# Optimization experiments

Measured on AMD Instinct MI355X. Metric: run time of the kernel, lower is better.

Reference implementation:

```python
"""Two layers of a bidirectional hybrid encoder trunk.

Each layer (sandwich RMSNorm + adaLN shift/scale/gate from conditioning c around every sub-layer):
  1. half-step SwiGLU FFN (macaron, residual weight 1/2)
  2. parallel token mixing on one shared normalised input h:
       one combined input projection -> [q | k | v | fourier group]
       branch A: differential attention (8 heads, two softmax maps per head, learned lambda,
                 rotary theta=10000 on full head dim, per-head RMSNorm, (1 - lambda_init) scale)
       branch B: FNet mixing: Re(2-D DFT over (positions, group channels)) for 8 channel groups
       each branch projected to D_MODEL, merged by per-channel sigmoid gates computed from h,
       then one output projection
  3. half-step SwiGLU FFN (macaron, residual weight 1/2)
Inputs:  x (BATCH, SEQ, D_MODEL) float32, c (BATCH, D_MODEL) float32, per-layer parameters stacked on a
         leading DEPTH axis.
Output:  (BATCH, SEQ, D_MODEL).
"""
import math
import jax, jax.numpy as jnp
from jax import lax

D_MODEL = 2048
BATCH = 1
SEQ = 16384
DEPTH = 2

N_DIFF_HEADS = 8
DIFF_HEAD_DIM = 64
DIFF_V_DIM = 2 * DIFF_HEAD_DIM
ATTN_WIDTH = N_DIFF_HEADS * 2 * DIFF_HEAD_DIM
N_FNET_GROUPS = 8
FNET_GROUP_DIM = 128
FNET_WIDTH = N_FNET_GROUPS * FNET_GROUP_DIM
IN_PROJ_WIDTH = 3 * ATTN_WIDTH + FNET_WIDTH
N_BRANCHES = 2
D_FF = 5632
N_SUBLAYERS = 3
N_MOD = 3
ROPE_THETA = 10000.0
Q_BLOCK = 128
NORM_EPS = 1e-6
SUBLN_EPS = 1e-5
LAMBDA_STD = 0.1
MACARON_WEIGHT = 0.5


def rms_norm(x, g, eps=NORM_EPS):
    xf = x.astype(jnp.float32)
    y = xf * lax.rsqrt(jnp.mean(xf * xf, axis=-1, keepdims=True) + eps)
    return (y * g.astype(jnp.float32)).astype(x.dtype)


def modulate(xn, shift, scale):
    return xn * (1.0 + scale[:, None, :]) + shift[:, None, :]


def rope_tables(seq, dim):
    pos = jnp.arange(seq, dtype=jnp.float32)
    inv_freq = ROPE_THETA ** (-jnp.arange(0, dim, 2, dtype=jnp.float32) / dim)
    ang = pos[:, None] * inv_freq[None, :]
    return jnp.cos(ang), jnp.sin(ang)


def apply_rope(t, cos, sin):
    half = t.shape[-1] // 2
    tf = t.astype(jnp.float32)
    t1, t2 = tf[..., :half], tf[..., half:]
    c = cos[None, :, None, None, :]
    s = sin[None, :, None, None, :]
    out = jnp.concatenate([t1 * c - t2 * s, t2 * c + t1 * s], axis=-1)
    return out.astype(t.dtype)


def swiglu(h, w_in, w_out):
    gu = h @ w_in
    g, u = jnp.split(gu, 2, axis=-1)
    return (jax.nn.silu(g) * u) @ w_out


def diff_attention(q, k, v, lam, lambda_init, subln_g):
    b, s, h, _, dh = q.shape
    n_blocks = s // Q_BLOCK
    scale = dh ** -0.5
    qb = q.reshape(b, n_blocks, Q_BLOCK, h, 2, dh).transpose(1, 0, 2, 3, 4, 5)

    def block(q_blk):
        sc = jnp.einsum('bqhmd,bkhmd->bhmqk', q_blk, k,
                        preferred_element_type=jnp.float32) * scale
        p = jax.nn.softmax(sc, axis=-1)
        a = p[:, :, 0] - lam * p[:, :, 1]
        return jnp.einsum('bhqk,bkhe->bqhe', a.astype(v.dtype), v)

    o = lax.map(block, qb)
    o = o.transpose(1, 0, 2, 3, 4).reshape(b, s, h, 2 * dh)
    o = rms_norm(o, subln_g, SUBLN_EPS) * (1.0 - lambda_init)
    return o.reshape(b, s, h * 2 * dh)


def fourier_mix(u):
    b, s, _ = u.shape
    uf = u.astype(jnp.float32).reshape(b, s, N_FNET_GROUPS, FNET_GROUP_DIM)
    y = jnp.fft.fftn(uf, axes=(1, 3), norm="ortho").real
    return y.reshape(b, s, FNET_WIDTH).astype(u.dtype)


def setup_inputs(seed: int = 0) -> dict:
    key = jax.random.key(seed)
    ks = jax.random.split(key, 20)
    L, D, F = DEPTH, D_MODEL, D_FF
    nrm = lambda k, shape, fan_in, mult=1.0: jax.random.normal(k, shape, jnp.float32) * (mult * fan_in ** -0.5)
    return {
        "x": jax.random.normal(ks[0], (BATCH, SEQ, D), jnp.float32),
        "c": jax.random.normal(ks[1], (BATCH, D), jnp.float32),
        "ada_w": nrm(ks[2], (L, D, N_SUBLAYERS * N_MOD * D), D, 0.5),
        "ada_b": 0.01 * jax.random.normal(ks[3], (L, N_SUBLAYERS * N_MOD * D), jnp.float32),
        "pre_norm_g": 1.0 + 0.02 * jax.random.normal(ks[4], (L, N_SUBLAYERS, D), jnp.float32),
        "post_norm_g": 1.0 + 0.02 * jax.random.normal(ks[5], (L, N_SUBLAYERS, D), jnp.float32),
        "ffn1_w_in": nrm(ks[6], (L, D, 2 * F), D),
        "ffn1_w_out": nrm(ks[7], (L, F, D), F),
        "mix_w_in": nrm(ks[8], (L, D, IN_PROJ_WIDTH), D),
        "lambda_qk": LAMBDA_STD * jax.random.normal(ks[9], (L, 4, DIFF_HEAD_DIM), jnp.float32),
        "subln_g": 1.0 + 0.02 * jax.random.normal(ks[10], (L, DIFF_V_DIM), jnp.float32),
        "attn_proj": nrm(ks[11], (L, ATTN_WIDTH, D), ATTN_WIDTH),
        "fnet_proj": nrm(ks[12], (L, FNET_WIDTH, D), FNET_WIDTH),
        "branch_gate_w": nrm(ks[13], (L, D, N_BRANCHES * D), D),
        "branch_gate_b": 0.01 * jax.random.normal(ks[14], (L, N_BRANCHES * D), jnp.float32),
        "mix_w_out": nrm(ks[15], (L, D, D), D),
        "ffn2_w_in": nrm(ks[16], (L, D, 2 * F), D),
        "ffn2_w_out": nrm(ks[17], (L, F, D), F),
    }


def reference(x, c, ada_w, ada_b, pre_norm_g, post_norm_g, ffn1_w_in, ffn1_w_out, mix_w_in,
              lambda_qk, subln_g, attn_proj, fnet_proj, branch_gate_w, branch_gate_b, mix_w_out,
              ffn2_w_in, ffn2_w_out):
    b, s, d = x.shape
    cos, sin = rope_tables(s, DIFF_HEAD_DIM)
    c_act = jax.nn.silu(c)
    for l in range(DEPTH):
        lambda_init = 0.8 - 0.6 * math.exp(-0.3 * l)
        mod = (c_act @ ada_w[l] + ada_b[l]).reshape(b, N_SUBLAYERS, N_MOD, d)

        h = modulate(rms_norm(x, pre_norm_g[l, 0]), mod[:, 0, 0], mod[:, 0, 1])
        y = swiglu(h, ffn1_w_in[l], ffn1_w_out[l])
        x = x + MACARON_WEIGHT * mod[:, 0, 2][:, None, :] * rms_norm(y, post_norm_g[l, 0])

        h = modulate(rms_norm(x, pre_norm_g[l, 1]), mod[:, 1, 0], mod[:, 1, 1])
        z = h @ mix_w_in[l]
        q, k, v, u = jnp.split(z, [ATTN_WIDTH, 2 * ATTN_WIDTH, 3 * ATTN_WIDTH], axis=-1)
        q = apply_rope(q.reshape(b, s, N_DIFF_HEADS, 2, DIFF_HEAD_DIM), cos, sin)
        k = apply_rope(k.reshape(b, s, N_DIFF_HEADS, 2, DIFF_HEAD_DIM), cos, sin)
        v = v.reshape(b, s, N_DIFF_HEADS, DIFF_V_DIM)
        lq = lambda_qk[l].astype(jnp.float32)
        lam = jnp.exp(jnp.sum(lq[0] * lq[1])) - jnp.exp(jnp.sum(lq[2] * lq[3])) + lambda_init
        y_attn = diff_attention(q, k, v, lam, lambda_init, subln_g[l]) @ attn_proj[l]
        y_fnet = fourier_mix(u) @ fnet_proj[l]
        gates = jax.nn.sigmoid(h @ branch_gate_w[l] + branch_gate_b[l])
        g_attn, g_fnet = jnp.split(gates, 2, axis=-1)
        y = (g_attn * y_attn + g_fnet * y_fnet) @ mix_w_out[l]
        x = x + mod[:, 1, 2][:, None, :] * rms_norm(y, post_norm_g[l, 1])

        h = modulate(rms_norm(x, pre_norm_g[l, 2]), mod[:, 2, 0], mod[:, 2, 1])
        y = swiglu(h, ffn2_w_in[l], ffn2_w_out[l])
        x = x + MACARON_WEIGHT * mod[:, 2, 2][:, None, :] * rms_norm(y, post_norm_g[l, 2])
    return x
```

## Files before the change

kernel.hip:

```cpp
#include <hip/hip_runtime.h>
#include <hip/hip_bf16.h>
#include <cstdio>
#include <cstdint>
#include <cmath>
namespace pg8 {
#define PG8_LAS __attribute__((address_space(3)))
typedef unsigned short bf16_t;
typedef short bf16x8 __attribute__((ext_vector_type(8)));
typedef float f32x4 __attribute__((ext_vector_type(4)));
typedef unsigned u32x4 __attribute__((ext_vector_type(4)));
constexpr int BM = 256, BK = 64, HALF = 128, HTB = HALF * BK * 2  , STAGE_BYTES = 8 * HTB, NXCD = 8, WGM = 8;

__host__ __device__ __forceinline__ int lds_byte(int r, int c) { const int st = (r >> 4) * 2 + (c >> 5), rr = r & 15, cc = c & 31, ob = rr * 64 + cc * 2; return st * 1024 + (ob ^ (((ob >> 9) & 1) << 5)); }
__host__ __device__ __forceinline__ void stage_rc(int b, int& R, int& C) { const int st = b / 1024, sb = b % 1024, swz = sb ^ (((sb >> 9) & 1) << 5); R = (st >> 1) * 16 + swz / 64; C = (st & 1) * 32 + (swz % 64) / 2; }
__host__ __device__ __forceinline__ int perm32(int rho) { const int n = rho >> 4, i = rho & 15; return 8 * (i >> 2) + 4 * n + (i & 3); }

struct Unit { int pm, pn; };
struct Gemm { const bf16_t* A; const bf16_t* Bt; int M, N, K; };

struct StaticOrder {
    int nM, nN, nwg, G, c;
    __host__ __device__ void init(int M, int N, int G_, int c_) { nM = M / BM; nN = N / BM; nwg = nM * nN; G = G_; c = c_; }
    __host__ __device__ bool next(int i, Unit& u) const {
        const long L = (long)i * G + c; if (L >= nwg) return false;
// ... 190 lines not shown
            PG8_STAGE(PG8_SB(0, 1), b2 + hstep, voffB);
            PG8_WAIT_V(6); PG8_BAR; PG8_MMA(1, 1, At, B1); PG8_BAR;
            PG8_LDB(B0, 1, 0); PG8_SCHED; PG8_LDA(At, 1, 0); PG8_STAGE(PG8_SA(0, 1), a2 + hstep, voffA);
            PG8_WAIT_L(8); PG8_BAR; PG8_WAIT_L(0); PG8_MMA(0, 0, At, B0); PG8_BAR; PG8_SCHED;
            PG8_LDB(B1, 1, 1); PG8_STAGE(PG8_SB(1, 0), b3, voffB);
            PG8_BAR; PG8_WAIT_L(0); PG8_MMA(0, 1, At, B1); PG8_BAR;
            PG8_LDA(At, 1, 1); PG8_STAGE(PG8_SA(1, 0), a3, voffA);
            PG8_BAR; PG8_WAIT_L(0); PG8_MMA(1, 0, At, B0); PG8_BAR; PG8_SCHED;
            PG8_STAGE(PG8_SB(1, 1), b3 + hstep, voffB);
            PG8_WAIT_V(6); PG8_BAR; PG8_MMA(1, 1, At, B1); PG8_BAR;
            }
        }
        if constexpr (ALIGN_EPI) { if (wr == 0) PG8_BAR; }
        if constexpr (!Epi::AFTER_DRAIN) { E(acc, cur, wr, wc, fr, fq); S.done(cur); }
        if (!has_next) break;
#pragma unroll
        for (int a = 0; a < 2; ++a)
#pragma unroll
            for (int b = 0; b < 2; ++b)
#pragma unroll
                for (int m = 0; m < 4; ++m)
#pragma unroll
                    for (int n = 0; n < 2; ++n) acc[a][b][m][n] = (f32x4){0.f, 0.f, 0.f, 0.f};
        cur = nxt; cA = nA; cB = nB; ++ui;
        if constexpr (ALIGN_EPI) { if (wr == 1) PG8_BAR; }
    }
    PG8_WAIT_V(0);
    if constexpr (!ALIGN_EPI) { if (wr == 0) PG8_BAR; }
    PG8_BAR;
    if constexpr (Epi::AFTER_DRAIN) { E.fused(acc, cur, wr, wc, fr, fq, lds, wid, lane); S.done(cur); }
#undef PG8_SA
#undef PG8_SB
#undef PG8_STAGE
#undef PG8_LDA
#undef PG8_LDB
#undef PG8_MMA
#undef PG8_WAIT_V
#undef PG8_WAIT_L
#undef PG8_BAR
#undef PG8_SCHED
}
}
namespace dattn {
#define DA_LAS __attribute__((address_space(3)))
typedef unsigned short bf16_t;
using bf16x8 = __attribute__((ext_vector_type(8))) short;
using s16x4  = __attribute__((ext_vector_type(4))) short;
using f32x16 = __attribute__((ext_vector_type(16))) float;
using u32x4  = __attribute__((ext_vector_type(4))) unsigned;
constexpr int NW = 8, QBLK = 32, KVBLK = 64, PITCH = 1024, LDO = 2048;
constexpr float SCALE = 0.125f;
constexpr float THR = 8.f;
constexpr int SHM_V = KVBLK * 128 * 2, SHM_K = KVBLK * 64 * 2;
constexpr int OFF_V = 0, OFF_K = 2 * SHM_V, OFF_WS = 2 * SHM_V + 2 * SHM_K, LDS_BYTES = OFF_WS + NW * 64 * 4;
#define DA_KSWZ(row, colB) ((row) * 128 + ((colB) ^ ((((row) >> 1) & 7) << 4)))
#define DA_SBAR() __builtin_amdgcn_sched_barrier(0)
__device__ __forceinline__ int crow(int r, int hi) { return (r & 3) + 8 * (r >> 2) + 4 * hi; }
typedef float cvt_f32x2 __attribute__((ext_vector_type(2))); typedef __bf16 cvt_bf16x2 __attribute__((ext_vector_type(2)));
__device__ __forceinline__ unsigned cvtpk(float lo, float hi) { const cvt_f32x2 v = {lo, hi}; return __builtin_bit_cast(unsigned, __builtin_convertvector(v, cvt_bf16x2)); }
constexpr float THR2 = THR * 1.4426950408889634f;
template <bool FIRST>
__device__ __forceinline__ void partialSM(f32x16& p0, f32x16& p1, float& mhat, f32x16& negm, float& alpha) {
  float pmax = fmaxf(p0[0], p0[1]);
#pragma unroll
  for (int r = 2; r < 16; ++r) pmax = fmaxf(pmax, p0[r]);
#pragma unroll
  for (int r = 0; r < 16; ++r) pmax = fmaxf(pmax, p1[r]);
  { auto rr = __builtin_amdgcn_permlane32_swap(__float_as_uint(pmax), __float_as_uint(pmax), false, false);
    pmax = fmaxf(__uint_as_float(rr[0]), __uint_as_float(rr[1])); }
  alpha = 1.f;
  if (FIRST || __builtin_expect(__any(pmax > THR2), 0)) {
    const float dl = FIRST ? pmax : fmaxf(pmax, 0.f);
    mhat += dl;
#pragma unroll
    for (int r = 0; r < 16; ++r) { p0[r] -= dl; p1[r] -= dl; }
#pragma unroll
    for (int r = 0; r < 16; ++r) negm[r] = -mhat;
    if (!FIRST) alpha = __builtin_amdgcn_exp2f(-dl);
  }
#pragma unroll
  for (int r = 0; r < 16; ++r) p0[r] = __builtin_amdgcn_exp2f(p0[r]);
}
__device__ __forceinline__ void finishSM(f32x16& p0, f32x16& p1, bf16x8& pa0, bf16x8& pa1, bf16x8& pa2, bf16x8& pa3) {
#pragma unroll
  for (int r = 0; r < 16; ++r) p1[r] = __builtin_amdgcn_exp2f(p1[r]);
#define DA_PK4(P, BASE, OUT) do { unsigned a0 = cvtpk(P[BASE + 0], P[BASE + 1]), a1 = cvtpk(P[BASE + 2], P[BASE + 3]);   \
    unsigned b0 = cvtpk(P[BASE + 4], P[BASE + 5]), b1 = cvtpk(P[BASE + 6], P[BASE + 7]);                              \
    auto r0 = __builtin_amdgcn_permlane32_swap(a0, b0, false, false); auto r1 = __builtin_amdgcn_permlane32_swap(a1, b1, false, false); \
    u32x4 w = {r0[0], r1[0], r0[1], r1[1]}; OUT = __builtin_bit_cast(bf16x8, w); } while (0)
  DA_PK4(p0, 0, pa0); DA_PK4(p0, 8, pa1); DA_PK4(p1, 0, pa2); DA_PK4(p1, 8, pa3);
}
__device__ __forceinline__ void qkt(f32x16& p0, f32x16& p1, const DA_LAS char* Ks, const bf16x8* qr, const f32x16& negm, int r32, int hi) {
#pragma unroll
  for (int d0 = 0; d0 < 4; ++d0) { const int cb = d0 * 32 + hi * 16;
    const bf16x8 b0 = *(const DA_LAS bf16x8*)(Ks + DA_KSWZ(r32, cb));
    const bf16x8 b1 = *(const DA_LAS bf16x8*)(Ks + DA_KSWZ(32 + r32, cb));
    p0 = __builtin_amdgcn_mfma_f32_32x32x16_bf16(b0, qr[d0], d0 == 0 ? negm : p0, 0, 0, 0);
    p1 = __builtin_amdgcn_mfma_f32_32x32x16_bf16(b1, qr[d0], d0 == 0 ? negm : p1, 0, 0, 0); }
}
__device__ __forceinline__ int v_st(int k, int c) { const int kk = (k & ~0xC) | ((k & 4) << 1) | ((k & 8) >> 1); return ((kk >> 3) * 4 + (c >> 5)) * 512 + ((kk & 7) * 32 + (c & 31)) * 2; }
__device__ __forceinline__ int v_rd_base(int lane) { return ((lane & 3) << 3) | (((lane >> 2) & 3) << 6) | (((lane >> 4) & 1) << 5) | (((lane >> 5) & 1) << 8); }
constexpr int v_rd_off(int d0, int ks, int half) { return d0 * 512 + ks * 4096 + half * 2048; }
template <int OFF> __device__ __forceinline__ s16x4 tr_read(int vb) {
  s16x4 r; asm volatile("ds_read_b64_tr_b16 %0, %1 offset:%2" : "=&v"(r) : "v"(vb), "i"(OFF) : "memory"); return r;
}
#define DA_PK(L, H) (bf16x8){L[0], L[1], L[2], L[3], H[0], H[1], H[2], H[3]}
template <int D0> __device__ __forceinline__ void pv_one(f32x16& od, int vb, bf16x8 pa0, bf16x8 pa1, bf16x8 pa2, bf16x8 pa3) {
  const s16x4 l0 = tr_read<v_rd_off(D0, 0, 0)>(vb), h0 = tr_read<v_rd_off(D0, 0, 1)>(vb), l1 = tr_read<v_rd_off(D0, 1, 0)>(vb), h1 = tr_read<v_rd_off(D0, 1, 1)>(vb);
  const s16x4 l2 = tr_read<v_rd_off(D0, 2, 0)>(vb), h2 = tr_read<v_rd_off(D0, 2, 1)>(vb), l3 = tr_read<v_rd_off(D0, 3, 0)>(vb), h3 = tr_read<v_rd_off(D0, 3, 1)>(vb);
  asm volatile("s_waitcnt lgkmcnt(0)" ::: "memory"); DA_SBAR();
  od = __builtin_amdgcn_mfma_f32_32x32x16_bf16(pa0, DA_PK(l0, h0), od, 0, 0, 0);
  od = __builtin_amdgcn_mfma_f32_32x32x16_bf16(pa1, DA_PK(l1, h1), od, 0, 0, 0);
  od = __builtin_amdgcn_mfma_f32_32x32x16_bf16(pa2, DA_PK(l2, h2), od, 0, 0, 0);
  od = __builtin_amdgcn_mfma_f32_32x32x16_bf16(pa3, DA_PK(l3, h3), od, 0, 0, 0);
}
__device__ __forceinline__ void pv_d0(f32x16* o, int vb, bf16x8 pa0, bf16x8 pa1, bf16x8 pa2, bf16x8 pa3) {
  pv_one<0>(o[0], vb, pa0, pa1, pa2, pa3); pv_one<1>(o[1], vb, pa0, pa1, pa2, pa3);
  { const bf16x8 ones = {0x3F80, 0x3F80, 0x3F80, 0x3F80, 0x3F80, 0x3F80, 0x3F80, 0x3F80};
    o[4] = __builtin_amdgcn_mfma_f32_32x32x16_bf16(pa0, ones, o[4], 0, 0, 0); o[4] = __builtin_amdgcn_mfma_f32_32x32x16_bf16(pa1, ones, o[4], 0, 0, 0);
    o[4] = __builtin_amdgcn_mfma_f32_32x32x16_bf16(pa2, ones, o[4], 0, 0, 0); o[4] = __builtin_amdgcn_mfma_f32_32x32x16_bf16(pa3, ones, o[4], 0, 0, 0); }
  pv_one<2>(o[2], vb, pa0, pa1, pa2, pa3); pv_one<3>(o[3], vb, pa0, pa1, pa2, pa3);
}
__device__ __forceinline__ void attn_unit(const bf16_t* __restrict__ Qb, const bf16_t* __restrict__ Kh, const bf16_t* __restrict__ Vh, float* __restrict__ Ob, int seq, DA_LAS char* lds) {
  int tid = threadIdx.x; asm volatile("" : "+v"(tid));
  const int wid = __builtin_amdgcn_readfirstlane(tid >> 6), lane = tid & 63, r32 = lane & 31, hi = lane >> 5;
  DA_LAS char* V_lds = lds + OFF_V; DA_LAS char* K_lds = lds + OFF_K;
  DA_LAS float* al_l = (DA_LAS float*)(lds + OFF_WS) + wid * 64;
  float mhat = 0.f; f32x16 o[5] = {}; f32x16 negm = {}; bf16x8 qr[4];
  const bf16_t* Qw = Qb + (long)(wid * QBLK + r32) * PITCH + hi * 8;
#pragma unroll
  for (int d0 = 0; d0 < 4; ++d0) qr[d0] = *(const bf16x8*)(Qw + d0 * 16);
  const int sr = tid >> 4, sc = (tid & 15) * 8, vst0 = v_st(sr, sc), vst1 = v_st(32 + sr, sc);
  const int kr = tid >> 3, kc = (tid & 7) * 8, kst = DA_KSWZ(kr, kc * 2);
  const int vb0 = (int)(unsigned)(size_t)V_lds + v_rd_base(lane);
  struct { bf16x8 vs0, vs1, ks0; } sr_[1];
#define DA_SLOAD(i, k0) do { sr_[i].vs0 = *(const bf16x8*)(&Vh[(long)((k0) + sr) * PITCH + sc]); sr_[i].vs1 = *(const bf16x8*)(&Vh[(long)((k0) + 32 + sr) * PITCH + sc]); \
    sr_[i].ks0 = *(const bf16x8*)(&Kh[(long)((k0) + kr) * PITCH + kc]); } while (0)
#define DA_SWRITE(b, i) do { *(DA_LAS bf16x8*)(V_lds + (b) * SHM_V + vst0) = sr_[i].vs0; *(DA_LAS bf16x8*)(V_lds + (b) * SHM_V + vst1) = sr_[i].vs1; \
    *(DA_LAS bf16x8*)(K_lds + (b) * SHM_K + kst) = sr_[i].ks0; } while (0)
#define DA_SWAIT() asm volatile("s_waitcnt vmcnt(0)" ::: "memory")
#define DA_RESC(a) do { if (__any((a) < 1.f)) { if (hi == 0) al_l[r32] = (a); asm volatile("s_waitcnt lgkmcnt(0)" ::: "memory"); \
    _Pragma("unroll") for (int d = 0; d < 5; ++d) _Pragma("unroll") for (int r = 0; r < 16; ++r) o[d][r] *= al_l[crow(r, hi)]; } } while (0)
  f32x16 pA0, pA1, pB0, pB1; float alA, alB; bf16x8 pa0, pa1, pa2, pa3; const int NT = seq / KVBLK;
  constexpr int SE = 0, SO = 0;
  DA_SLOAD(SE, 0); asm volatile("s_waitcnt vmcnt(0)" ::: "memory"); DA_SWRITE(0, SE); __syncthreads();
  qkt(pA0, pA1, K_lds, qr, negm, r32, hi); partialSM<true>(pA0, pA1, mhat, negm, alA);
  DA_SLOAD(SO, KVBLK);
  DA_SWAIT(); DA_SWRITE(1, SO); __syncthreads();
  for (int j = 1; j + 1 < NT; j += 2) {
    DA_SBAR(); qkt(pB0, pB1, K_lds + SHM_K, qr, negm, r32, hi);
    finishSM(pA0, pA1, pa0, pa1, pa2, pa3); DA_SBAR();
    DA_SLOAD(SE, (j + 1) * KVBLK); DA_SBAR();
    pv_d0(o, vb0, pa0, pa1, pa2, pa3); partialSM<false>(pB0, pB1, mhat, negm, alB);
    __syncthreads(); DA_SWAIT(); DA_SWRITE(0, SE);
    DA_RESC(alB); __syncthreads();
    DA_SBAR(); qkt(pA0, pA1, K_lds, qr, negm, r32, hi);
    finishSM(pB0, pB1, pa0, pa1, pa2, pa3); DA_SBAR();
    DA_SLOAD(SO, (j + 2) * KVBLK); DA_SBAR();
    pv_d0(o, vb0 + SHM_V, pa0, pa1, pa2, pa3); partialSM<false>(pA0, pA1, mhat, negm, alA);
    __syncthreads(); DA_SWAIT(); DA_SWRITE(1, SO);
    DA_RESC(alA); __syncthreads();
  }
  DA_SBAR(); qkt(pB0, pB1, K_lds + SHM_K, qr, negm, r32, hi);
  finishSM(pA0, pA1, pa0, pa1, pa2, pa3); DA_SBAR();
  pv_d0(o, vb0, pa0, pa1, pa2, pa3); partialSM<false>(pB0, pB1, mhat, negm, alB);
  __syncthreads(); DA_RESC(alB);
  finishSM(pB0, pB1, pa0, pa1, pa2, pa3); DA_SBAR();
  pv_d0(o, vb0 + SHM_V, pa0, pa1, pa2, pa3);
  float* Ow = Ob + (long)(wid * QBLK) * LDO;
#pragma unroll
  for (int r = 0; r < 16; ++r) { const int orow = crow(r, hi); const float rl = __builtin_amdgcn_rcpf(o[4][r]);
#pragma unroll
    for (int d0 = 0; d0 < 4; ++d0) Ow[(long)orow * LDO + d0 * 32 + r32] = o[d0][r] * rl; }
  asm volatile("s_waitcnt lgkmcnt(0)" ::: "memory"); __syncthreads();
#undef DA_SLOAD
#undef DA_SWRITE
#undef DA_SWAIT
#undef DA_RESC
}
}

constexpr int NWAVES = 8;
constexpr int SEQ = 16384, DM = 2048, FF = 5632, AW = 1024, NHEAD = 8, FW = 1024, NGRP = 8, GD = 128, DEPTH = 2;
constexpr int NMOD = 9 * DM;
constexpr int KSPLIT = 16;
constexpr float NORM_EPS = 1e-6f, SUBLN_EPS = 1e-5f;

constexpr size_t MiB = 1u << 20;
constexpr size_t WS_CTL = 0, CTL_ZERO_BYTES = 1 * MiB;
constexpr size_t WS_COS = 1 * MiB, WS_SIN = 3 * MiB;
constexpr size_t WS_DFTC = 5 * MiB, WS_DFTS = 5 * MiB + 32768, WS_TW = 5 * MiB + 65536;
constexpr size_t WS_MODP = 6 * MiB;
constexpr size_t WS_MODF = 9 * MiB;
constexpr size_t WS_LAM = WS_MODF + (size_t)DEPTH * 9 * DM * 4;
constexpr size_t WS_W = 10 * MiB, W_LAYER = 180 * MiB;
constexpr size_t W_1IN = 0, W_1OUT = 44 * MiB, W_MIX = 66 * MiB, W_AP = 98 * MiB, W_FP = 102 * MiB, W_MO = 106 * MiB, W_2IN = 114 * MiB, W_2OUT = 158 * MiB;
constexpr size_t WS_H = 370 * MiB, WS_Y = 434 * MiB, WS_ACT = 498 * MiB, WS_M1 = 674 * MiB, WS_O = 802 * MiB, WS_END = 930 * MiB;
constexpr size_t WS_TRE = WS_Y, WS_TIM = WS_Y + 32 * MiB;
constexpr size_t WS_GATE = WS_ACT;
constexpr size_t WS_Q = WS_M1, WS_K = WS_M1 + 32 * MiB, WS_V = WS_M1 + 64 * MiB, WS_U = WS_M1 + 96 * MiB;
constexpr size_t WS_YF = WS_M1, WS_AO = WS_M1 + 32 * MiB, WS_MG = WS_M1 + 64 * MiB;
constexpr size_t WS_TT = WS_O;
constexpr int CW_TMO = 0, CW_CODE = 1, CW_BAR = 4096, CW_CHK = 16384;

constexpr int RING_OFF = 0, PHASE_LDS = 143360;
constexpr int LDSCTL_OFF = PHASE_LDS, MISC_OFF = LDSCTL_OFF + 320;
constexpr int LDS_BYTES = 147456;
static_assert(MISC_OFF + 128 <= LDS_BYTES, "LDS map");

#define GAS __attribute__((address_space(1)))
#define LAS __attribute__((address_space(3)))
typedef unsigned short bf16;
typedef unsigned v4u __attribute__((ext_vector_type(4)));
typedef unsigned v2u __attribute__((ext_vector_type(2)));
typedef float f32x4 __attribute__((ext_vector_type(4)));
typedef float f32x16 __attribute__((ext_vector_type(16)));
typedef short bf16x8 __attribute__((ext_vector_type(8)));
typedef short s16x4 __attribute__((ext_vector_type(4)));
typedef GAS unsigned gu32;
#define RLX_AGENT __ATOMIC_RELAXED, __HIP_MEMORY_SCOPE_AGENT
#define LDS_WAIT() asm volatile("s_waitcnt lgkmcnt(0)" ::: "memory")
#define VM_WAIT() asm volatile("s_waitcnt vmcnt(0)" ::: "memory")
__device__ __forceinline__ unsigned f2bf(float f) { unsigned u = __builtin_bit_cast(unsigned, f); return (u + 0x7fffu + ((u >> 16) & 1u)) >> 16; }
__device__ __forceinline__ unsigned pk2(float lo, float hi) { return f2bf(lo) | (f2bf(hi) << 16); }
__device__ __forceinline__ float bfl(unsigned w) { return __builtin_bit_cast(float, w << 16); }
__device__ __forceinline__ float bfh(unsigned w) { return __builtin_bit_cast(float, w & 0xffff0000u); }
__device__ __forceinline__ float wave_sum(float v) {
#pragma unroll
    for (int o = 1; o < 64; o <<= 1) v += __shfl_xor(v, o);
    return v;
}
// ... 4 lines not shown
    const double x2 = x * x;
    double sp = -1.0 / 1307674368000.0; sp = sp * x2 + 1.0 / 6227020800.0; sp = sp * x2 - 1.0 / 39916800.0; sp = sp * x2 + 1.0 / 362880.0; sp = sp * x2 - 1.0 / 5040.0; sp = sp * x2 + 1.0 / 120.0; sp = sp * x2 - 1.0 / 6.0; sp = sp * x2 + 1.0;
    const double sx = sp * x;
    double cp = 1.0 / 20922789888000.0; cp = cp * x2 - 1.0 / 87178291200.0; cp = cp * x2 + 1.0 / 479001600.0; cp = cp * x2 - 1.0 / 3628800.0; cp = cp * x2 + 1.0 / 40320.0; cp = cp * x2 - 1.0 / 720.0; cp = cp * x2 + 1.0 / 24.0; cp = cp * x2 - 0.5; cp = cp * x2 + 1.0;
    const int qi = ((int)q) & 3;
    s = (qi == 0) ? sx : (qi == 1) ? cp : (qi == 2) ? -sx : -cp;
    c = (qi == 0) ? cp : (qi == 1) ? -sx : (qi == 2) ? -cp : sx;
}
__constant__ float ROPE_INV_FREQ[32] = {1.f,0.749894261f,0.562341332f,0.421696514f,0.316227764f,0.237137377f,0.177827939f,0.133352131f,0.100000001f,0.0749894157f,0.0562341325f,0.0421696529f,0.0316227749f,0.0237137377f,0.0177827943f,0.0133352149f,0.00999999978f,0.00749894185f,0.00562341325f,0.00421696482f,0.00316227763f,0.00237137359f,0.00177827943f,0.00133352145f,0.00100000005f,0.000749894243f,0.000562341302f,0.000421696517f,0.000316227757f,0.00023713737f,0.00017782794f,0.00013335215f};

#define XB_TMO      128
#define XB_XCNT(j)  (256  + 64 * (j))
#define XB_XSUB(j)  (1280 + 64 * (j))
#define XB_XGEN(j)  (2304 + 64 * (j))
#define XB_TOP      3328
#define XB_TOPGEN   3392
#define XCD_BAR_WORDS 3456
#define XB_SPIN_CAP (1u << 18)

__device__ __forceinline__ unsigned xb_ld(unsigned* p)              { return __hip_atomic_load(p, __ATOMIC_RELAXED, __HIP_MEMORY_SCOPE_AGENT); }
__device__ __forceinline__ unsigned xb_add(unsigned* p, unsigned v) { return __hip_atomic_fetch_add(p, v, __ATOMIC_RELAXED, __HIP_MEMORY_SCOPE_AGENT); }
__device__ __forceinline__ unsigned xb_xcc_id() { return (unsigned)__builtin_amdgcn_s_getreg((3 << 11) | 20) & 0xFu; }
#define XB_SPIN(cond, bar) do { unsigned _sp = 0; while (cond) { __builtin_amdgcn_s_sleep(1); \
    if ((++_sp & 255u) == 0u) { if (xb_ld(&(bar)[XB_TMO])) break; if (_sp > XB_SPIN_CAP) { atomicAdd(&(bar)[XB_TMO], 1u); break; } } } } while (0)

struct XcdBarrier {
    unsigned* bar; unsigned x;
    volatile LAS unsigned* st;
};

__device__ __forceinline__ XcdBarrier xcd_barrier_post(unsigned* bar, volatile LAS unsigned* st) {
    XcdBarrier b; b.bar = bar; b.x = xb_xcc_id(); b.st = st;
    if (threadIdx.x == 0) (void)xb_add(&bar[XB_XCNT(b.x)], 1u);
    return b;
}
__device__ __forceinline__ void xcd_barrier_complete(unsigned* bar, unsigned x, unsigned& nloc, unsigned& nx) {
    const unsigned G = gridDim.x * gridDim.y * gridDim.z;
    unsigned sum, cnt, mine, sp = 0u;
    for (;;) {
        sum = 0u; cnt = 0u; mine = 0u;
#pragma unroll
        for (unsigned j = 0; j < 16; ++j) { const unsigned c = xb_ld(&bar[XB_XCNT(j)]); sum += c; cnt += (c > 0u) ? 1u : 0u; mine = (j == x) ? c : mine; }
        if (sum == G) break;
        __builtin_amdgcn_s_sleep(1);
        if ((++sp & 255u) == 0u) { if (xb_ld(&bar[XB_TMO])) break; if (sp > XB_SPIN_CAP) { atomicAdd(&bar[XB_TMO], 1u); break; } }
    }
    nloc = mine > 0u ? mine : 1u; nx = cnt > 0u ? cnt : 1u;
}

__device__ __forceinline__ void xcd_barrier(const XcdBarrier& b) {
    asm volatile("s_waitcnt vmcnt(0)" ::: "memory");
    __syncthreads();
    if (threadIdx.x == 0) {
        unsigned* bar = b.bar;
        __builtin_amdgcn_s_waitcnt(0);
        unsigned nloc = b.st[0], nx = b.st[1];
        if (nloc == 0u) { xcd_barrier_complete(bar, b.x, nloc, nx); b.st[0] = nloc; b.st[1] = nx; }
        const unsigned old = xb_add(&bar[XB_XSUB(b.x)], 1u);
        const unsigned gen = old / nloc;
        if (old + 1u == (gen + 1u) * nloc) {
            __builtin_amdgcn_fence(__ATOMIC_RELEASE, "agent");
            asm volatile("s_waitcnt vmcnt(0)" ::: "memory");
            const unsigned og = xb_add(&bar[XB_TOP], 1u);
            const unsigned tg = og / nx;
            if (og + 1u == (tg + 1u) * nx) xb_add(&bar[XB_TOPGEN], 1u);
            else XB_SPIN(xb_ld(&bar[XB_TOPGEN]) == tg, bar);
            __builtin_amdgcn_fence(__ATOMIC_ACQUIRE, "agent");
            xb_add(&bar[XB_XGEN(b.x)], 1u);
            asm volatile("s_waitcnt vmcnt(0)" ::: "memory");
        } else {
            XB_SPIN(xb_ld(&bar[XB_XGEN(b.x)]) == gen, bar);
            __builtin_amdgcn_fence(__ATOMIC_ACQUIRE, "agent");
            asm volatile("s_waitcnt vmcnt(0)" ::: "memory");
        }
    }
    __syncthreads();
}
struct Frame {
    LAS unsigned char* lds;
    volatile LAS unsigned* MISC;
    gu32* ctl;
    int tid, lane, wave;
    int vcu, G;
    unsigned char* ws;
};

__device__ __forceinline__ int wt_row(int mode, int row_off, int n0) {
    if (mode == 1) { const int up = n0 >= FF ? 1 : 0, j = n0 - up * FF; return (j >> 7) * 256 + up * 128 + (j & 127); }
    if (mode == 2) { if (n0 < 2048) { const int ch = n0 >> 6, d = n0 & 63; return 256 * (ch >> 2) + 128 * (d >> 5) + 32 * (ch & 3) + (d & 31); } return n0; }
    return row_off + n0;
}
__device__ __forceinline__ void p0_transpose_item(const float* W, int K, int N, bf16* WT, int mode, int row_off, LAS float* scr, int item, int lane) {
    const int nblk = N / 32, kb = item / nblk, nb = item % nblk, k0 = 64 * kb, n0 = 32 * nb;
#pragma unroll 8
    for (int i = 0; i < 32; ++i) { const int kk = 2 * i + (lane >> 5); scr[kk * 33 + (lane & 31)] = W[(size_t)(k0 + kk) * N + n0 + (lane & 31)]; }
    LDS_WAIT(); asm volatile("" ::: "memory");
    const int c = lane & 7, rbase = wt_row(mode, row_off, n0);
#pragma unroll
    for (int j = 0; j < 4; ++j) { const int n = (lane >> 3) + 8 * j; const LAS float* s = scr + (8 * c) * 33 + n;
        v4u o; o.x = pk2(s[0 * 33], s[1 * 33]); o.y = pk2(s[2 * 33], s[3 * 33]); o.z = pk2(s[4 * 33], s[5 * 33]); o.w = pk2(s[6 * 33], s[7 * 33]);
        *(GAS v4u*)(WT + (size_t)(rbase + n) * K + k0 + 8 * c) = o; }
    LDS_WAIT(); asm volatile("" ::: "memory");
}
struct In18 { const float* p[18]; };
__device__ __forceinline__ void p0_prologue(Frame& F, const In18& in) {
    LAS float* scr = (LAS float*)(F.lds + RING_OFF + F.wave * 16384);
    const int gw = F.vcu * NWAVES + F.wave, NGW = F.G * NWAVES;
    constexpr int I0 = 32 * 352, I1 = 88 * 64, I2 = 32 * 128, I3 = 32 * 128, I4 = 16 * 64, I5 = 16 * 64, I6 = 32 * 64, IL = 2 * I0 + 2 * I1 + I2 + I3 + I4 + I5 + I6;
    for (int it = gw; it < DEPTH * IL; it += NGW) {
        const int l = it / IL; int r = it % IL;
        bf16* wl = (bf16*)(F.ws + WS_W + (size_t)l * W_LAYER);
        if (r < I0) { p0_transpose_item(in.p[6] + (size_t)l * DM * 2 * FF, DM, 2 * FF, (bf16*)((unsigned char*)wl + W_1IN), 1, 0, scr, r, F.lane); continue; } r -= I0;
        if (r < I1) { p0_transpose_item(in.p[7] + (size_t)l * FF * DM, FF, DM, (bf16*)((unsigned char*)wl + W_1OUT), 0, 0, scr, r, F.lane); continue; } r -= I1;
        if (r < I2) { p0_transpose_item(in.p[8] + (size_t)l * DM * 4096, DM, 4096, (bf16*)((unsigned char*)wl + W_MIX), 2, 0, scr, r, F.lane); continue; } r -= I2;
        if (r < I3) { p0_transpose_item(in.p[13] + (size_t)l * DM * 4096, DM, 4096, (bf16*)((unsigned char*)wl + W_MIX), 0, 4096, scr, r, F.lane); continue; } r -= I3;
        if (r < I4) { p0_transpose_item(in.p[11] + (size_t)l * AW * DM, AW, DM, (bf16*)((unsigned char*)wl + W_AP), 0, 0, scr, r, F.lane); continue; } r -= I4;
        if (r < I5) { p0_transpose_item(in.p[12] + (size_t)l * FW * DM, FW, DM, (bf16*)((unsigned char*)wl + W_FP), 0, 0, scr, r, F.lane); continue; } r -= I5;
        if (r < I6) { p0_transpose_item(in.p[15] + (size_t)l * DM * DM, DM, DM, (bf16*)((unsigned char*)wl + W_MO), 0, 0, scr, r, F.lane); continue; } r -= I6;
        if (r < I0) { p0_transpose_item(in.p[16] + (size_t)l * DM * 2 * FF, DM, 2 * FF, (bf16*)((unsigned char*)wl + W_2IN), 1, 0, scr, r, F.lane); continue; } r -= I0;
        p0_transpose_item(in.p[17] + (size_t)l * FF * DM, FF, DM, (bf16*)((unsigned char*)wl + W_2OUT), 0, 0, scr, r, F.lane);
    }
    {
        constexpr int NCB = NMOD / 256, KR = DM / KSPLIT;
        const float* cvec = in.p[1]; float* modp = (float*)(F.ws + WS_MODP);
// ... 293 lines not shown
```

Before: 9.937 ms.

## Restructure diff-attention inner loop with triple-buffered direct-to-LDS loads and ping-pong wave groups

Rewrites the attention unit's KV loop. K/V tiles now go straight from global memory into LDS with global_load_lds across three slots instead of being staged through registers, and the two wave groups run offset phases so one group's softmax overlaps the other's MFMA work. The row-sum is now kept in a register rather than computed with an extra ones-matrix MFMA, and K fragments are prefetched ahead of the QK^T step. This is meant to hide load latency and cut MFMA and VGPR pressure, at the cost of more LDS, fragile hand-placed waitcnt and barrier scheduling, and correctness risk at the pipeline edges.

```diff
diff --git a/kernel.hip b/kernel.hip
--- a/kernel.hip
+++ b/kernel.hip
@@ -266,15 +266,14 @@
 constexpr float SCALE = 0.125f;
 constexpr float THR = 8.f;
 constexpr int SHM_V = KVBLK * 128 * 2, SHM_K = KVBLK * 64 * 2;
-constexpr int OFF_V = 0, OFF_K = 2 * SHM_V, OFF_WS = 2 * SHM_V + 2 * SHM_K, LDS_BYTES = OFF_WS + NW * 64 * 4;
+constexpr int NSLOT = 3, OFF_V = 0, OFF_K = NSLOT * SHM_V, OFF_WS = NSLOT * (SHM_V + SHM_K), LDS_BYTES = OFF_WS + NW * 64 * 4;
 #define DA_KSWZ(row, colB) ((row) * 128 + ((colB) ^ ((((row) >> 1) & 7) << 4)))
 #define DA_SBAR() __builtin_amdgcn_sched_barrier(0)
 __device__ __forceinline__ int crow(int r, int hi) { return (r & 3) + 8 * (r >> 2) + 4 * hi; }
 typedef float cvt_f32x2 __attribute__((ext_vector_type(2))); typedef __bf16 cvt_bf16x2 __attribute__((ext_vector_type(2)));
 __device__ __forceinline__ unsigned cvtpk(float lo, float hi) { const cvt_f32x2 v = {lo, hi}; return __builtin_bit_cast(unsigned, __builtin_convertvector(v, cvt_bf16x2)); }
 constexpr float THR2 = THR * 1.4426950408889634f;
-template <bool FIRST>
-__device__ __forceinline__ void partialSM(f32x16& p0, f32x16& p1, float& mhat, f32x16& negm, float& alpha) {
+__device__ __forceinline__ void softmax_tile(f32x16& p0, f32x16& p1, float& mhat, bool first, float& alpha, float& l_reg, bf16x8& pa0, bf16x8& pa1, bf16x8& pa2, bf16x8& pa3) {
   float pmax = fmaxf(p0[0], p0[1]);
 #pragma unroll
   for (int r = 2; r < 16; ++r) pmax = fmaxf(pmax, p0[r]);
@@ -283,27 +282,33 @@
   { auto rr = __builtin_amdgcn_permlane32_swap(__float_as_uint(pmax), __float_as_uint(pmax), false, false);
     pmax = fmaxf(__uint_as_float(rr[0]), __uint_as_float(rr[1])); }
   alpha = 1.f;
-  if (FIRST || __builtin_expect(__any(pmax > THR2), 0)) {
-    const float dl = FIRST ? pmax : fmaxf(pmax, 0.f);
+  if (first || __builtin_expect(__any(pmax > THR2), 0)) {
+    const float dl = first ? pmax : fmaxf(pmax, 0.f);
     mhat += dl;
 #pragma unroll
     for (int r = 0; r < 16; ++r) { p0[r] -= dl; p1[r] -= dl; }
-#pragma unroll
-    for (int r = 0; r < 16; ++r) negm[r] = -mhat;
-    if (!FIRST) alpha = __builtin_amdgcn_exp2f(-dl);
+    alpha = first ? 1.f : __builtin_amdgcn_exp2f(-dl);
   }
 #pragma unroll
   for (int r = 0; r < 16; ++r) p0[r] = __builtin_amdgcn_exp2f(p0[r]);
-}
-__device__ __forceinline__ void finishSM(f32x16& p0, f32x16& p1, bf16x8& pa0, bf16x8& pa1, bf16x8& pa2, bf16x8& pa3) {
 #pragma unroll
   for (int r = 0; r < 16; ++r) p1[r] = __builtin_amdgcn_exp2f(p1[r]);
+  { float ps = (p0[0] + p0[1]) + (p1[0] + p1[1]);
+#pragma unroll
+    for (int r = 2; r < 16; r += 2) ps += (p0[r] + p0[r + 1]) + (p1[r] + p1[r + 1]);
+    l_reg = l_reg * alpha + ps; }
 #define DA_PK4(P, BASE, OUT) do { unsigned a0 = cvtpk(P[BASE + 0], P[BASE + 1]), a1 = cvtpk(P[BASE + 2], P[BASE + 3]);   \
     unsigned b0 = cvtpk(P[BASE + 4], P[BASE + 5]), b1 = cvtpk(P[BASE + 6], P[BASE + 7]);                              \
     auto r0 = __builtin_amdgcn_permlane32_swap(a0, b0, false, false); auto r1 = __builtin_amdgcn_permlane32_swap(a1, b1, false, false); \
     u32x4 w = {r0[0], r1[0], r0[1], r1[1]}; OUT = __builtin_bit_cast(bf16x8, w); } while (0)
   DA_PK4(p0, 0, pa0); DA_PK4(p0, 8, pa1); DA_PK4(p1, 0, pa2); DA_PK4(p1, 8, pa3);
-}
+  { const float nm = -mhat;
+#pragma unroll
+    for (int r = 0; r < 16; ++r) { p0[r] = nm; p1[r] = nm; } }
+}
+__device__ __forceinline__ void glds16(const void* gsrc, unsigned lds_dst) { unsigned keep;
+  asm volatile("s_mov_b32 %0, m0\n\ts_mov_b32 m0, %2\n\ts_nop 0\n\tglobal_load_lds_dwordx4 %1, off\n\ts_mov_b32 m0, %0" : "=&s"(keep) : "v"(gsrc), "s"(lds_dst) : "memory"); }
+#define DA_WAIT_BAR(N) do { __builtin_amdgcn_sched_barrier(0); asm volatile("s_waitcnt vmcnt(" #N ") lgkmcnt(0)\n\ts_barrier" ::: "memory"); __builtin_amdgcn_sched_barrier(0); } while (0)
 __device__ __forceinline__ void qkt(f32x16& p0, f32x16& p1, const DA_LAS char* Ks, const bf16x8* qr, const f32x16& negm, int r32, int hi) {
 #pragma unroll
   for (int d0 = 0; d0 < 4; ++d0) { const int cb = d0 * 32 + hi * 16;
@@ -335,62 +340,172 @@
     o[4] = __builtin_amdgcn_mfma_f32_32x32x16_bf16(pa2, ones, o[4], 0, 0, 0); o[4] = __builtin_amdgcn_mfma_f32_32x32x16_bf16(pa3, ones, o[4], 0, 0, 0); }
   pv_one<2>(o[2], vb, pa0, pa1, pa2, pa3); pv_one<3>(o[3], vb, pa0, pa1, pa2, pa3);
 }
+template <int KS> __device__ __forceinline__ void ld_vfr(s16x4 (&l)[4], s16x4 (&h)[4], int vb) {
+  l[0] = tr_read<v_rd_off(0, KS, 0)>(vb); h[0] = tr_read<v_rd_off(0, KS, 1)>(vb); l[1] = tr_read<v_rd_off(1, KS, 0)>(vb); h[1] = tr_read<v_rd_off(1, KS, 1)>(vb);
+  l[2] = tr_read<v_rd_off(2, KS, 0)>(vb); h[2] = tr_read<v_rd_off(2, KS, 1)>(vb); l[3] = tr_read<v_rd_off(3, KS, 0)>(vb); h[3] = tr_read<v_rd_off(3, KS, 1)>(vb);
+}
+__device__ __forceinline__ void mma_vchunk(f32x16* o, const s16x4 (&l)[4], const s16x4 (&h)[4], bf16x8 pa) {
+  o[0] = __builtin_amdgcn_mfma_f32_32x32x16_bf16(pa, DA_PK(l[0], h[0]), o[0], 0, 0, 0); o[1] = __builtin_amdgcn_mfma_f32_32x32x16_bf16(pa, DA_PK(l[1], h[1]), o[1], 0, 0, 0);
+  o[2] = __builtin_amdgcn_mfma_f32_32x32x16_bf16(pa, DA_PK(l[2], h[2]), o[2], 0, 0, 0); o[3] = __builtin_amdgcn_mfma_f32_32x32x16_bf16(pa, DA_PK(l[3], h[3]), o[3], 0, 0, 0);
+}
+#define DA_LGKM(N) do { asm volatile("s_waitcnt lgkmcnt(" #N ")" ::: "memory"); DA_SBAR(); } while (0)
+template <bool HAS_QK, bool HAS_PV>
+__device__ __forceinline__ void m_segment(f32x16& p0, f32x16& p1, const DA_LAS char* Ks, const bf16x8* qr, const f32x16& negm, f32x16* o, int vb, bf16x8 pa0, bf16x8 pa1, bf16x8 pa2, bf16x8 pa3, int r32, int hi) {
+  bf16x8 kf0[4], kf1[4]; s16x4 la[4], ha[4], lb[4], hb[4];
+  __builtin_amdgcn_s_setprio(2);
+  if (HAS_QK) {
+#pragma unroll
+    for (int d0 = 0; d0 < 4; ++d0) { const int cb = d0 * 32 + hi * 16; kf0[d0] = *(const DA_LAS bf16x8*)(Ks + DA_KSWZ(r32, cb)); kf1[d0] = *(const DA_LAS bf16x8*)(Ks + DA_KSWZ(32 + r32, cb)); }
+    DA_SBAR();
+  }
+  if (HAS_QK) {
+    DA_LGKM(0);
+#pragma unroll
+    for (int d0 = 0; d0 < 2; ++d0) { p0 = __builtin_amdgcn_mfma_f32_32x32x16_bf16(kf0[d0], qr[d0], d0 == 0 ? negm : p0, 0, 0, 0); p1 = __builtin_amdgcn_mfma_f32_32x32x16_bf16(kf1[d0], qr[d0], d0 == 0 ? negm : p1, 0, 0, 0); }
+    DA_SBAR();
+  }
+  if (HAS_PV) ld_vfr<0>(la, ha, vb);
+  if (HAS_QK) {
+#pragma unroll
+    for (int d0 = 2; d0 < 4; ++d0) { p0 = __builtin_amdgcn_mfma_f32_32x32x16_bf16(kf0[d0], qr[d0], p0, 0, 0, 0); p1 = __builtin_amdgcn_mfma_f32_32x32x16_bf16(kf1[d0], qr[d0], p1, 0, 0, 0); }
+  }
+  if (HAS_PV) {
+    DA_SBAR(); ld_vfr<1>(lb, hb, vb); DA_LGKM(8); mma_vchunk(o, la, ha, pa0); DA_SBAR();
+    ld_vfr<2>(la, ha, vb); DA_LGKM(8); mma_vchunk(o, lb, hb, pa1); DA_SBAR();
+    ld_vfr<3>(lb, hb, vb); DA_LGKM(8); mma_vchunk(o, la, ha, pa2); DA_SBAR();
+    DA_LGKM(0); mma_vchunk(o, lb, hb, pa3);
+  }
+  __builtin_amdgcn_s_setprio(0);
+}
+struct Pre { bf16x8 kf0[2], kf1[2]; };
+template <int OFF> __device__ __forceinline__ bf16x8 lds_rd128(int a) { bf16x8 r; asm volatile("ds_read_b128 %0, %1 offset:%2" : "=&v"(r) : "v"(a), "i"(OFF) : "memory"); return r; }
+__device__ __forceinline__ void prefetch_k(Pre& P, int kbase, int r32, int hi) {
+  const int sw = ((r32 >> 1) & 7) << 4, a0 = kbase + r32 * 128 + ((hi * 16) ^ sw), a1 = kbase + r32 * 128 + ((32 + hi * 16) ^ sw);
+  P.kf0[0] = lds_rd128<0>(a0); P.kf1[0] = lds_rd128<4096>(a0); P.kf0[1] = lds_rd128<0>(a1); P.kf1[1] = lds_rd128<4096>(a1);
+}
+template <bool HAS_QK, bool HAS_PV>
+__device__ __forceinline__ void m_segment2(f32x16& p0, f32x16& p1, Pre& P, int kbase, const bf16x8* qr, f32x16* o, int vb, bf16x8 pa0, bf16x8 pa1, bf16x8 pa2, bf16x8 pa3, int r32, int hi) {
+  s16x4 l0[4], h0[4], l1[4], h1[4], l2[4], h2[4], l3[4], h3[4]; bf16x8 k20, k21, k30, k31;
+  __builtin_amdgcn_s_setprio(2);
+  if (HAS_QK) { const int sw = ((r32 >> 1) & 7) << 4, a2 = kbase + r32 * 128 + ((64 + hi * 16) ^ sw), a3 = kbase + r32 * 128 + ((96 + hi * 16) ^ sw);
+    k20 = lds_rd128<0>(a2); k21 = lds_rd128<4096>(a2); k30 = lds_rd128<0>(a3); k31 = lds_rd128<4096>(a3); }
+  if (HAS_PV) ld_vfr<0>(l0, h0, vb);
+  if (HAS_QK) {
+    DA_SBAR();
+    p0 = __builtin_amdgcn_mfma_f32_32x32x16_bf16(P.kf0[0], qr[0], p0, 0, 0, 0); p1 = __builtin_amdgcn_mfma_f32_32x32x16_bf16(P.kf1[0], qr[0], p1, 0, 0, 0);
+    p0 = __builtin_amdgcn_mfma_f32_32x32x16_bf16(P.kf0[1], qr[1], p0, 0, 0, 0); p1 = __builtin_amdgcn_mfma_f32_32x32x16_bf16(P.kf1[1], qr[1], p1, 0, 0, 0);
+    DA_SBAR();
+    if (HAS_PV) { DA_LGKM(8); ld_vfr<1>(l1, h1, vb); } else DA_LGKM(0);
+    p0 = __builtin_amdgcn_mfma_f32_32x32x16_bf16(k20, qr[2], p0, 0, 0, 0); p1 = __builtin_amdgcn_mfma_f32_32x32x16_bf16(k21, qr[2], p1, 0, 0, 0);
+    p0 = __builtin_amdgcn_mfma_f32_32x32x16_bf16(k30, qr[3], p0, 0, 0, 0); p1 = __builtin_amdgcn_mfma_f32_32x32x16_bf16(k31, qr[3], p1, 0, 0, 0);
+    DA_SBAR();
+  } else if (HAS_PV) ld_vfr<1>(l1, h1, vb);
+  if (HAS_PV) {
+    DA_LGKM(8); ld_vfr<2>(l2, h2, vb); mma_vchunk(o, l0, h0, pa0); DA_SBAR();
+    DA_LGKM(8); ld_vfr<3>(l3, h3, vb); mma_vchunk(o, l1, h1, pa1); DA_SBAR();
+    DA_LGKM(8); mma_vchunk(o, l2, h2, pa2); DA_SBAR();
+    DA_LGKM(0); mma_vchunk(o, l3, h3, pa3);
+  }
+  __builtin_amdgcn_s_setprio(0);
+}
 __device__ __forceinline__ void attn_unit(const bf16_t* __restrict__ Qb, const bf16_t* __restrict__ Kh, const bf16_t* __restrict__ Vh, float* __restrict__ Ob, int seq, DA_LAS char* lds) {
   int tid = threadIdx.x; asm volatile("" : "+v"(tid));
   const int wid = __builtin_amdgcn_readfirstlane(tid >> 6), lane = tid & 63, r32 = lane & 31, hi = lane >> 5;
-  DA_LAS char* V_lds = lds + OFF_V; DA_LAS char* K_lds = lds + OFF_K;
+  const bool grpA = wid < 4;
+  const DA_LAS char* V_lds = lds + OFF_V; const DA_LAS char* K_lds = lds + OFF_K;
   DA_LAS float* al_l = (DA_LAS float*)(lds + OFF_WS) + wid * 64;
-  float mhat = 0.f; f32x16 o[5] = {}; f32x16 negm = {}; bf16x8 qr[4];
+  const unsigned lds0 = (unsigned)(size_t)lds;
+  const int krow = 8 * wid + (lane >> 3), kpiece = (lane & 7) ^ ((krow >> 1) & 7);
+  const bf16_t* ksrc = Kh + (long)krow * PITCH + kpiece * 8;
+  const int vkk = 8 * wid + ((lane & 31) >> 2), vkey = (vkk & ~0xC) | ((vkk & 4) << 1) | ((vkk & 8) >> 1);
+  const bf16_t* vsrc = Vh + (long)vkey * PITCH + (lane >> 5) * 32 + (lane & 3) * 8;
+  const unsigned kdst = lds0 + OFF_K + wid * 1024, vdst = lds0 + OFF_V + wid * 2048;
+#define DA_DMA_K(t, slot) glds16(ksrc + (long)(t) * KVBLK * PITCH, (unsigned)__builtin_amdgcn_readfirstlane(kdst + (slot) * SHM_K))
+#define DA_DMA_V(t, slot) do { glds16(vsrc + (long)(t) * KVBLK * PITCH, (unsigned)__builtin_amdgcn_readfirstlane(vdst + (slot) * SHM_V)); \
+    glds16(vsrc + (long)(t) * KVBLK * PITCH + 64, (unsigned)__builtin_amdgcn_readfirstlane(vdst + (slot) * SHM_V + 1024)); } while (0)
+  const int NT = seq / KVBLK;
+  DA_DMA_K(0, 0); DA_DMA_K(1, 1); DA_DMA_V(0, 0);
+  float mhat = 0.f, alpha = 1.f, l_reg = 0.f; f32x16 o[4] = {}; bf16x8 qr[4]; f32x16 p0 = {}, p1 = {}; bf16x8 pa0, pa1, pa2, pa3;
   const bf16_t* Qw = Qb + (long)(wid * QBLK + r32) * PITCH + hi * 8;
 #pragma unroll
   for (int d0 = 0; d0 < 4; ++d0) qr[d0] = *(const bf16x8*)(Qw + d0 * 16);
-  const int sr = tid >> 4, sc = (tid & 15) * 8, vst0 = v_st(sr, sc), vst1 = v_st(32 + sr, sc);
-  const int kr = tid >> 3, kc = (tid & 7) * 8, kst = DA_KSWZ(kr, kc * 2);
   const int vb0 = (int)(unsigned)(size_t)V_lds + v_rd_base(lane);
-  struct { bf16x8 vs0, vs1, ks0; } sr_[1];
-#define DA_SLOAD(i, k0) do { sr_[i].vs0 = *(const bf16x8*)(&Vh[(long)((k0) + sr) * PITCH + sc]); sr_[i].vs1 = *(const bf16x8*)(&Vh[(long)((k0) + 32 + sr) * PITCH + sc]); \
-    sr_[i].ks0 = *(const bf16x8*)(&Kh[(long)((k0) + kr) * PITCH + kc]); } while (0)
-#define DA_SWRITE(b, i) do { *(DA_LAS bf16x8*)(V_lds + (b) * SHM_V + vst0) = sr_[i].vs0; *(DA_LAS bf16x8*)(V_lds + (b) * SHM_V + vst1) = sr_[i].vs1; \
-    *(DA_LAS bf16x8*)(K_lds + (b) * SHM_K + kst) = sr_[i].ks0; } while (0)
-#define DA_SWAIT() asm volatile("s_waitcnt vmcnt(0)" ::: "memory")
 #define DA_RESC(a) do { if (__any((a) < 1.f)) { if (hi == 0) al_l[r32] = (a); asm volatile("s_waitcnt lgkmcnt(0)" ::: "memory"); \
-    _Pragma("unroll") for (int d = 0; d < 5; ++d) _Pragma("unroll") for (int r = 0; r < 16; ++r) o[d][r] *= al_l[crow(r, hi)]; } } while (0)
-  f32x16 pA0, pA1, pB0, pB1; float alA, alB; bf16x8 pa0, pa1, pa2, pa3; const int NT = seq / KVBLK;
-  constexpr int SE = 0, SO = 0;
-  DA_SLOAD(SE, 0); asm volatile("s_waitcnt vmcnt(0)" ::: "memory"); DA_SWRITE(0, SE); __syncthreads();
-  qkt(pA0, pA1, K_lds, qr, negm, r32, hi); partialSM<true>(pA0, pA1, mhat, negm, alA);
-  DA_SLOAD(SO, KVBLK);
-  DA_SWAIT(); DA_SWRITE(1, SO); __syncthreads();
-  for (int j = 1; j + 1 < NT; j += 2) {
-    DA_SBAR(); qkt(pB0, pB1, K_lds + SHM_K, qr, negm, r32, hi);
-    finishSM(pA0, pA1, pa0, pa1, pa2, pa3); DA_SBAR();
-    DA_SLOAD(SE, (j + 1) * KVBLK); DA_SBAR();
-    pv_d0(o, vb0, pa0, pa1, pa2, pa3); partialSM<false>(pB0, pB1, mhat, negm, alB);
-    __syncthreads(); DA_SWAIT(); DA_SWRITE(0, SE);
-    DA_RESC(alB); __syncthreads();
-    DA_SBAR(); qkt(pA0, pA1, K_lds, qr, negm, r32, hi);
-    finishSM(pB0, pB1, pa0, pa1, pa2, pa3); DA_SBAR();
-    DA_SLOAD(SO, (j + 2) * KVBLK); DA_SBAR();
-    pv_d0(o, vb0 + SHM_V, pa0, pa1, pa2, pa3); partialSM<false>(pA0, pA1, mhat, negm, alA);
-    __syncthreads(); DA_SWAIT(); DA_SWRITE(1, SO);
-    DA_RESC(alA); __syncthreads();
+    _Pragma("unroll") for (int d = 0; d < 4; ++d) _Pragma("unroll") for (int r = 0; r < 16; ++r) o[d][r] *= al_l[crow(r, hi)]; } } while (0)
+#define DA_SEG_V(first) do { softmax_tile(p0, p1, mhat, (first), alpha, l_reg, pa0, pa1, pa2, pa3); DA_RESC(alpha); } while (0)
+  asm volatile("s_waitcnt vmcnt(3)" ::: "memory");
+  DA_WAIT_BAR(3);
+  int m0 = 0, m1 = 1, m2 = 2;
+  Pre P; const int kb0 = (int)(unsigned)(size_t)K_lds;
+#define DA_PREF_K(slot) prefetch_k(P, kb0 + (slot) * SHM_K, r32, hi)
+  if (grpA) {
+    DA_DMA_K(2, 2); DA_DMA_V(1, 1);
+    DA_PREF_K(0); DA_LGKM(0);
+    m_segment2<true, false>(p0, p1, P, kb0, qr, o, vb0, pa0, pa1, pa2, pa3, r32, hi);
+    DA_WAIT_BAR(3);
+    DA_PREF_K(1);
+    DA_SEG_V(true);
+    DA_WAIT_BAR(3);
+    DA_DMA_K(3, 0); DA_DMA_V(2, 2);
+    m_segment2<true, true>(p0, p1, P, kb0 + SHM_K, qr, o, vb0, pa0, pa1, pa2, pa3, r32, hi);
+    DA_WAIT_BAR(3);
+    m0 = 1; m1 = 2; m2 = 0;
+#pragma unroll 1
+    for (int t = 1; t + 1 < NT; ++t) {
+      DA_PREF_K(m1);
+      DA_SEG_V(false);
+      DA_WAIT_BAR(3);
+      if (t + 3 < NT) DA_DMA_K(t + 3, m0);
+      if (t + 2 < NT) DA_DMA_V(t + 2, m2);
+      m_segment2<true, true>(p0, p1, P, kb0 + m1 * SHM_K, qr, o, vb0 + m0 * SHM_V, pa0, pa1, pa2, pa3, r32, hi);
+      if (t + 3 < NT) DA_WAIT_BAR(3); else DA_WAIT_BAR(0);
+      { const int mm = m0; m0 = m1; m1 = m2; m2 = mm; }
+    }
+
+    DA_SEG_V(false);
+    DA_WAIT_BAR(0);
+    m_segment2<false, true>(p0, p1, P, kb0, qr, o, vb0 + m0 * SHM_V, pa0, pa1, pa2, pa3, r32, hi);
+  } else {
+    DA_DMA_K(2, 2); DA_DMA_V(1, 1);
+    DA_PREF_K(0);
+    DA_WAIT_BAR(3);
+    m_segment2<true, false>(p0, p1, P, kb0, qr, o, vb0, pa0, pa1, pa2, pa3, r32, hi);
+    DA_WAIT_BAR(3);
+    DA_DMA_K(3, 0); DA_DMA_V(2, 2);
+    DA_PREF_K(1);
+    DA_SEG_V(true);
+    DA_WAIT_BAR(3);
+    m0 = 1; m1 = 2; m2 = 0;
+#pragma unroll 1
+    for (int t = 1; t + 1 < NT; ++t) {
+      m_segment2<true, true>(p0, p1, P, kb0 + m0 * SHM_K, qr, o, vb0 + m2 * SHM_V, pa0, pa1, pa2, pa3, r32, hi);
+      DA_WAIT_BAR(3);
+      if (t + 3 < NT) DA_DMA_K(t + 3, m0);
+      if (t + 2 < NT) DA_DMA_V(t + 2, m2);
+      DA_PREF_K(m1);
+      DA_SEG_V(false);
+      if (t + 3 < NT) DA_WAIT_BAR(3); else DA_WAIT_BAR(0);
+      { const int mm = m0; m0 = m1; m1 = m2; m2 = mm; }
+    }
+    m_segment2<true, true>(p0, p1, P, kb0 + m0 * SHM_K, qr, o, vb0 + m2 * SHM_V, pa0, pa1, pa2, pa3, r32, hi);
+    DA_WAIT_BAR(0);
+
+    DA_SEG_V(false);
+    m_segment2<false, true>(p0, p1, P, kb0, qr, o, vb0 + m0 * SHM_V, pa0, pa1, pa2, pa3, r32, hi);
   }
-  DA_SBAR(); qkt(pB0, pB1, K_lds + SHM_K, qr, negm, r32, hi);
-  finishSM(pA0, pA1, pa0, pa1, pa2, pa3); DA_SBAR();
-  pv_d0(o, vb0, pa0, pa1, pa2, pa3); partialSM<false>(pB0, pB1, mhat, negm, alB);
-  __syncthreads(); DA_RESC(alB);
-  finishSM(pB0, pB1, pa0, pa1, pa2, pa3); DA_SBAR();
-  pv_d0(o, vb0 + SHM_V, pa0, pa1, pa2, pa3);
+#undef DA_PREF_K
+  { auto rr = __builtin_amdgcn_permlane32_swap(__float_as_uint(l_reg), __float_as_uint(l_reg), false, false); l_reg = __uint_as_float(rr[0]) + __uint_as_float(rr[1]); }
+  if (hi == 0) al_l[r32] = l_reg; asm volatile("s_waitcnt lgkmcnt(0)" ::: "memory");
   float* Ow = Ob + (long)(wid * QBLK) * LDO;
 #pragma unroll
-  for (int r = 0; r < 16; ++r) { const int orow = crow(r, hi); const float rl = __builtin_amdgcn_rcpf(o[4][r]);
+  for (int r = 0; r < 16; ++r) { const int orow = crow(r, hi); const float rl = __builtin_amdgcn_rcpf(al_l[orow]);
 #pragma unroll
     for (int d0 = 0; d0 < 4; ++d0) Ow[(long)orow * LDO + d0 * 32 + r32] = o[d0][r] * rl; }
-  asm volatile("s_waitcnt lgkmcnt(0)" ::: "memory"); __syncthreads();
-#undef DA_SLOAD
-#undef DA_SWRITE
-#undef DA_SWAIT
+  DA_WAIT_BAR(0);
+#undef DA_DMA_K
+#undef DA_DMA_V
 #undef DA_RESC
+#undef DA_SEG_V
 }
 }
 
@@ -501,11 +616,11 @@
     asm volatile("s_waitcnt vmcnt(0)" ::: "memory");
     __syncthreads();
     if (threadIdx.x == 0) {
-        unsigned* bar = b.bar;
+        unsigned* bar = b.bar; unsigned bx = b.x; asm volatile("" : "+s"(bx));
         __builtin_amdgcn_s_waitcnt(0);
         unsigned nloc = b.st[0], nx = b.st[1];
-        if (nloc == 0u) { xcd_barrier_complete(bar, b.x, nloc, nx); b.st[0] = nloc; b.st[1] = nx; }
-        const unsigned old = xb_add(&bar[XB_XSUB(b.x)], 1u);
+        if (nloc == 0u) { xcd_barrier_complete(bar, bx, nloc, nx); b.st[0] = nloc; b.st[1] = nx; }
+        const unsigned old = xb_add(&bar[XB_XSUB(bx)], 1u);
         const unsigned gen = old / nloc;
         if (old + 1u == (gen + 1u) * nloc) {
             __builtin_amdgcn_fence(__ATOMIC_RELEASE, "agent");
@@ -515,10 +630,10 @@
             if (og + 1u == (tg + 1u) * nx) xb_add(&bar[XB_TOPGEN], 1u);
             else XB_SPIN(xb_ld(&bar[XB_TOPGEN]) == tg, bar);
             __builtin_amdgcn_fence(__ATOMIC_ACQUIRE, "agent");
-            xb_add(&bar[XB_XGEN(b.x)], 1u);
+            xb_add(&bar[XB_XGEN(bx)], 1u);
             asm volatile("s_waitcnt vmcnt(0)" ::: "memory");
         } else {
-            XB_SPIN(xb_ld(&bar[XB_XGEN(b.x)]) == gen, bar);
+            XB_SPIN(xb_ld(&bar[XB_XGEN(bx)]) == gen, bar);
             __builtin_amdgcn_fence(__ATOMIC_ACQUIRE, "agent");
             asm volatile("s_waitcnt vmcnt(0)" ::: "memory");
         }
```

New measurement: 9.645 ms. 2.9% less time.
